# Kernel optimization log

Hardware: AMD Instinct MI355X
Metric: run time of the kernel (lower is better)

The kernel has to match this reference:

```python
"""One inference step of a hybrid diffusion / flow-matching backbone (DEPTH = 2 trunk layers).

Layer 0 (even): one combined input projection feeds two parallel head groups:
  A = differential softmax attention (4 heads, q/k halves of 64 dims, values of 128 dims,
      2-D axial rotary on latent tokens, per-head RMSNorm, (1 - lambda_init) scaling), and
  B = chunked spatial-gating MLP (4 groups x 128 channels, u * (W_s LN(v) + b) within 128-token chunks);
  their outputs are concatenated into one output projection.
Layer 1 (odd): C = short gated convolution y = W_out(B * conv3(C * W_in x)), centred depthwise width 3.
Every layer: adaLN shift/scale/gate from SiLU(c) (latent) or SiLU(c_ctx) (context), DeepNorm post-LN
  x <- LN(alpha * x + gate * f(x * (1 + scale) + shift)), followed by a squared-ReLU MLP (hidden 4*D_MODEL)
  with the same update rule.
Context tokens read only context tokens; latent queries of A attend in one softmax to all context keys
(cached, no position) plus all latent keys (with 2-D rotary). B and C treat context and latent as separate sequences.

Inputs:  x_prompt (BATCH, SEQ, D_MODEL), x_sample (DEC_BATCH, DEC_SEQ, D_MODEL),
         cache_k0 (DEC_BATCH, PAST_LEN, N_HEADS_A, 2, HEAD_DIM_A), cache_v0 (DEC_BATCH, PAST_LEN, N_HEADS_A, V_DIM_A),
         c (DEC_BATCH, D_MODEL), c_ctx (D_MODEL,), then the layer weights.
Outputs: (y_prompt (BATCH, SEQ, D_MODEL), y_sample (DEC_BATCH, DEC_SEQ, D_MODEL),
          new_k0 (BATCH, SEQ, N_HEADS_A, 2, HEAD_DIM_A), new_v0 (BATCH, SEQ, N_HEADS_A, V_DIM_A))
"""
import math
import jax, jax.numpy as jnp
from jax import lax

D_MODEL = 1024
BATCH = 32
SEQ = 256
DEPTH = 2
DEC_BATCH = 4
DEC_SEQ = 4096
PAST_LEN = 256

GRID_W = 64
N_HEADS_A = 4
HEAD_DIM_A = 64
V_DIM_A = 2 * HEAD_DIM_A
QK_WIDTH = N_HEADS_A * 2 * HEAD_DIM_A
WIDTH_A = N_HEADS_A * V_DIM_A
N_GROUPS_B = 4
CHUNK = 128
GROUP_DIM_B = 128
WIDTH_B = N_GROUPS_B * GROUP_DIM_B
IN_WIDTH_0 = 2 * QK_WIDTH + WIDTH_A + 2 * WIDTH_B
MIX_WIDTH_0 = WIDTH_A + WIDTH_B
WIDTH_C = D_MODEL
CONV_W = 3
D_FF = 4 * D_MODEL
ROPE_BASE = 10000.0
ROPE_PAIRS = HEAD_DIM_A // 4
LN_EPS = 1e-5
Q_BLOCK = 128
ALPHA = (2 * DEPTH) ** 0.25
BETA = (8 * DEPTH) ** -0.25
LAMBDA_INIT_0 = 0.8 - 0.6 * math.exp(-0.3 * 0)


def layer_norm(x, g, b):
    xf = x.astype(jnp.float32)
    mu = jnp.mean(xf, -1, keepdims=True)
    var = jnp.mean(jnp.square(xf - mu), -1, keepdims=True)
    return ((xf - mu) * lax.rsqrt(var + LN_EPS)).astype(x.dtype) * g + b


def layer_norm_plain(x):
    xf = x.astype(jnp.float32)
    mu = jnp.mean(xf, -1, keepdims=True)
    var = jnp.mean(jnp.square(xf - mu), -1, keepdims=True)
    return ((xf - mu) * lax.rsqrt(var + LN_EPS)).astype(x.dtype)


def rms_norm(x, g):
    xf = x.astype(jnp.float32)
    return (xf * lax.rsqrt(jnp.mean(jnp.square(xf), -1, keepdims=True) + LN_EPS)).astype(x.dtype) * g


def adaln(cvec, w_mod, b_mod):
    m = jax.nn.silu(cvec) @ w_mod + b_mod
    return [t[:, None, :] for t in jnp.split(m, 6, axis=-1)]


def grid_angles(n):
    rows = n // GRID_W
    row = jnp.repeat(jnp.arange(rows, dtype=jnp.float32), GRID_W)
    col = jnp.tile(jnp.arange(GRID_W, dtype=jnp.float32), rows)
    inv = 1.0 / (ROPE_BASE ** (jnp.arange(ROPE_PAIRS, dtype=jnp.float32) / ROPE_PAIRS))
    return row[:, None] * inv, col[:, None] * inv


def rotate(x, ang):
    cos = jnp.cos(ang)[:, None, None, :].astype(x.dtype)
    sin = jnp.sin(ang)[:, None, None, :].astype(x.dtype)
    x1, x2 = jnp.split(x, 2, axis=-1)
    return jnp.concatenate([x1 * cos - x2 * sin, x1 * sin + x2 * cos], axis=-1)


def axial_rope(x, ang_r, ang_c):
    half = HEAD_DIM_A // 2
    return jnp.concatenate([rotate(x[..., :half], ang_r), rotate(x[..., half:], ang_c)], axis=-1)


def diff_lambda(lq1, lk1, lq2, lk2, lambda_init):
    f = jnp.float32
    return (jnp.exp(jnp.sum(lq1.astype(f) * lk1.astype(f)))
            - jnp.exp(jnp.sum(lq2.astype(f) * lk2.astype(f))) + lambda_init)


def diff_attend(q, k, v, lam):
    s = jnp.einsum('bqhid,bkhid->bhiqk', q, k).astype(jnp.float32) * (HEAD_DIM_A ** -0.5)
    p = jax.nn.softmax(s, axis=-1)
    a = p[:, :, 0] - lam * p[:, :, 1]
    return jnp.einsum('bhqk,bkhv->bqhv', a.astype(v.dtype), v)


def blocked_diff_attend(q, k, v, lam):
    b, n = q.shape[:2]
    nb = n // Q_BLOCK
    qb = jnp.moveaxis(q.reshape(b, nb, Q_BLOCK, N_HEADS_A, 2, HEAD_DIM_A), 1, 0)
    ob = lax.map(lambda qi: diff_attend(qi, k, v, lam), qb)
    return jnp.moveaxis(ob, 0, 1).reshape(b, n, N_HEADS_A, V_DIM_A)


def ab_project(h, w_in):
    b, n, _ = h.shape
    q, k, v, u, g = jnp.split(h @ w_in, [QK_WIDTH, 2 * QK_WIDTH, 2 * QK_WIDTH + WIDTH_A,
                                         2 * QK_WIDTH + WIDTH_A + WIDTH_B], axis=-1)
    return (q.reshape(b, n, N_HEADS_A, 2, HEAD_DIM_A), k.reshape(b, n, N_HEADS_A, 2, HEAD_DIM_A),
            v.reshape(b, n, N_HEADS_A, V_DIM_A), u.reshape(b, n, N_GROUPS_B, GROUP_DIM_B),
            g.reshape(b, n, N_GROUPS_B, GROUP_DIM_B))


def chunk_sgu(u, v, sgu_w, sgu_b):
    b, n = u.shape[:2]
    vc = layer_norm_plain(v).reshape(b, n // CHUNK, CHUNK, N_GROUPS_B, GROUP_DIM_B)
    mixed = jnp.einsum('gpq,bcqgd->bcpgd', sgu_w, vc) + sgu_b.T[None, None, :, :, None]
    return u * mixed.reshape(b, n, N_GROUPS_B, GROUP_DIM_B)


def ab_output(attn, u, g, subln_g, sgu_w, sgu_b, w_out):
    b, n = attn.shape[:2]
    a = rms_norm(attn, subln_g) * (1.0 - LAMBDA_INIT_0)
    s = chunk_sgu(u, g, sgu_w, sgu_b)
    return jnp.concatenate([a.reshape(b, n, WIDTH_A), s.reshape(b, n, WIDTH_B)], axis=-1) @ w_out


def short_conv_mixer(h, w_in, conv_w, w_out):
    bg, cg, xt = jnp.split(h @ w_in, 3, axis=-1)
    z = cg * xt
    n = h.shape[1]
    pad = CONV_W // 2
    zp = jnp.pad(z, ((0, 0), (pad, pad), (0, 0)))
    y = zp[:, 0:n] * conv_w[0]
    for j in range(1, CONV_W):
        y = y + zp[:, j:j + n] * conv_w[j]
    return (bg * y) @ w_out


def sq_relu_mlp(h, w1, w2):
    return jnp.square(jax.nn.relu(h @ w1)) @ w2


def setup_inputs(seed: int = 0) -> dict:
    key = jax.random.key(seed)
    ks = iter(jax.random.split(key, 64))
    f = jnp.float32
    d = D_MODEL

    def nrm(shape, scale):
        return jax.random.normal(next(ks), shape, f) * scale

    return {
        'x_prompt': nrm((BATCH, SEQ, d), 1.0),
        'x_sample': nrm((DEC_BATCH, DEC_SEQ, d), 1.0),
        'cache_k0': nrm((DEC_BATCH, PAST_LEN, N_HEADS_A, 2, HEAD_DIM_A), 1.0),
        'cache_v0': nrm((DEC_BATCH, PAST_LEN, N_HEADS_A, V_DIM_A), 1.0),
        'c': nrm((DEC_BATCH, d), 1.0),
        'c_ctx': nrm((d,), 1.0),
        'w_mod0': nrm((d, 6 * d), d ** -0.5),
        'b_mod0': nrm((6 * d,), 0.02),
        'w_in0': nrm((d, IN_WIDTH_0), d ** -0.5),
        'lambda_q1_0': nrm((HEAD_DIM_A,), 0.1),
        'lambda_k1_0': nrm((HEAD_DIM_A,), 0.1),
        'lambda_q2_0': nrm((HEAD_DIM_A,), 0.1),
        'lambda_k2_0': nrm((HEAD_DIM_A,), 0.1),
        'subln_g0': 1.0 + nrm((V_DIM_A,), 0.02),
        'sgu_w0': nrm((N_GROUPS_B, CHUNK, CHUNK), CHUNK ** -0.5),
        'sgu_b0': 1.0 + nrm((N_GROUPS_B, CHUNK), 0.02),
        'w_out0': nrm((MIX_WIDTH_0, d), BETA * MIX_WIDTH_0 ** -0.5),
        'ln_mix_g0': 1.0 + nrm((d,), 0.02),
        'ln_mix_b0': nrm((d,), 0.02),
        'w_ff1_0': nrm((d, D_FF), d ** -0.5),
        'w_ff2_0': nrm((D_FF, d), BETA * D_FF ** -0.5),
        'ln_ff_g0': 1.0 + nrm((d,), 0.02),
        'ln_ff_b0': nrm((d,), 0.02),
        'w_mod1': nrm((d, 6 * d), d ** -0.5),
        'b_mod1': nrm((6 * d,), 0.02),
        'w_in1': nrm((d, 3 * WIDTH_C), d ** -0.5),
        'conv_w1': nrm((CONV_W, WIDTH_C), CONV_W ** -0.5),
        'w_out1': nrm((WIDTH_C, d), BETA * WIDTH_C ** -0.5),
        'ln_mix_g1': 1.0 + nrm((d,), 0.02),
        'ln_mix_b1': nrm((d,), 0.02),
        'w_ff1_1': nrm((d, D_FF), d ** -0.5),
        'w_ff2_1': nrm((D_FF, d), BETA * D_FF ** -0.5),
        'ln_ff_g1': 1.0 + nrm((d,), 0.02),
        'ln_ff_b1': nrm((d,), 0.02),
    }


def reference(x_prompt, x_sample, cache_k0, cache_v0, c, c_ctx,
              w_mod0, b_mod0, w_in0, lambda_q1_0, lambda_k1_0, lambda_q2_0, lambda_k2_0,
              subln_g0, sgu_w0, sgu_b0, w_out0, ln_mix_g0, ln_mix_b0, w_ff1_0, w_ff2_0,
              ln_ff_g0, ln_ff_b0,
              w_mod1, b_mod1, w_in1, conv_w1, w_out1, ln_mix_g1, ln_mix_b1, w_ff1_1, w_ff2_1,
              ln_ff_g1, ln_ff_b1):
    shared = ((w_mod0, b_mod0, ln_mix_g0, ln_mix_b0, w_ff1_0, w_ff2_0, ln_ff_g0, ln_ff_b0),
              (w_mod1, b_mod1, ln_mix_g1, ln_mix_b1, w_ff1_1, w_ff2_1, ln_ff_g1, ln_ff_b1))
    ang_r, ang_c = grid_angles(x_sample.shape[1])
    xp, xs = x_prompt, x_sample
    new_k0 = new_v0 = None
    for layer in range(DEPTH):
        w_mod, b_mod, g_mix, bt_mix, w_ff1, w_ff2, g_ff, bt_ff = shared[layer]
        sh_p, sc_p, ga_p, shf_p, scf_p, gaf_p = adaln(c_ctx[None, :], w_mod, b_mod)
        sh_s, sc_s, ga_s, shf_s, scf_s, gaf_s = adaln(c, w_mod, b_mod)
        hp = xp * (1.0 + sc_p) + sh_p
        hs = xs * (1.0 + sc_s) + sh_s
        if layer % 2 == 0:
            lam = diff_lambda(lambda_q1_0, lambda_k1_0, lambda_q2_0, lambda_k2_0, LAMBDA_INIT_0)
            qp, kp, vp, up, gp = ab_project(hp, w_in0)
            out_p = ab_output(diff_attend(qp, kp, vp, lam), up, gp, subln_g0, sgu_w0, sgu_b0, w_out0)
            new_k0, new_v0 = kp, vp
            qs, ks_, vs, us, gs = ab_project(hs, w_in0)
            qs = axial_rope(qs, ang_r, ang_c)
            k_all = jnp.concatenate([cache_k0, axial_rope(ks_, ang_r, ang_c)], axis=1)
            v_all = jnp.concatenate([cache_v0, vs], axis=1)
            out_s = ab_output(blocked_diff_attend(qs, k_all, v_all, lam), us, gs,
                              subln_g0, sgu_w0, sgu_b0, w_out0)
        else:
            out_p = short_conv_mixer(hp, w_in1, conv_w1, w_out1)
            out_s = short_conv_mixer(hs, w_in1, conv_w1, w_out1)
        xp = layer_norm(ALPHA * xp + ga_p * out_p, g_mix, bt_mix)
        xs = layer_norm(ALPHA * xs + ga_s * out_s, g_mix, bt_mix)
        fp = sq_relu_mlp(xp * (1.0 + scf_p) + shf_p, w_ff1, w_ff2)
        fs = sq_relu_mlp(xs * (1.0 + scf_s) + shf_s, w_ff1, w_ff2)
        xp = layer_norm(ALPHA * xp + gaf_p * fp, g_ff, bt_ff)
        xs = layer_norm(ALPHA * xs + gaf_s * fs, g_ff, bt_ff)
    return (xp, xs, new_k0, new_v0)
```

## Files before the change

kernel.hip:

```cpp
#include <hip/hip_runtime.h>
#include <hip/hip_cooperative_groups.h>
#include <hip/hip_bf16.h>
#include <cstdio>
#include <cstdint>
namespace cg = cooperative_groups;

#ifndef MK_PER_PHASE
#define MK_PER_PHASE 0
#endif

constexpr int DM = 1024, MP = 8192, MS = 16384, MT = MP + MS;
constexpr int NCOND = 5, MODW = 6 * DM;
constexpr int IN0 = 2560, IN1 = 3072, DFF = 4096;
constexpr float ALPHA_F = 1.4142135623730951f;
constexpr float LN_EPS_F = 1e-5f;
constexpr float LAMBDA_INIT = 0.2f;
constexpr int MHALF = MT / 2;

constexpr size_t WS_MOD  = 0;
constexpr size_t WS_CTL  = 246272;
constexpr size_t WS_CK   = 262144;
constexpr size_t WS_CV   = WS_CK + 1048576;
constexpr size_t WS_WIN0 = WS_CV + 1048576;
constexpr size_t WS_WOUT0 = WS_WIN0 + (size_t)IN0 * DM * 2;
constexpr size_t WS_WFF1_0 = WS_WOUT0 + (size_t)DM * DM * 2;
constexpr size_t WS_WFF2_0 = WS_WFF1_0 + (size_t)DFF * DM * 2;
constexpr size_t WS_WIN1 = WS_WFF2_0 + (size_t)DFF * DM * 2;
constexpr size_t WS_WOUT1 = WS_WIN1 + (size_t)IN1 * DM * 2;
constexpr size_t WS_WFF1_1 = WS_WOUT1 + (size_t)DM * DM * 2;
constexpr size_t WS_WFF2_1 = WS_WFF1_1 + (size_t)DFF * DM * 2;
constexpr size_t WS_HB   = WS_WFF2_1 + (size_t)DFF * DM * 2;
constexpr size_t WS_R1   = WS_HB + (size_t)MT * DM * 2;
constexpr size_t WS_END  = WS_R1 + (size_t)MT * IN1 * 2;
static_assert(WS_END <= 268435456ull, "workspace budget (256 MiB)");
static_assert((size_t)MHALF * DFF * 2 <= (size_t)MT * IN1 * 2, "hidden half fits R1");
constexpr int LDS_BYTES = 131072 + 4096;

__device__ __forceinline__ int opaque_tid() { int t = threadIdx.x; asm volatile("" : "+v"(t)); return t; }
namespace pg8 {
#define PG8_LAS __attribute__((address_space(3)))
typedef unsigned short bf16_t;
typedef short bf16x8 __attribute__((ext_vector_type(8)));
typedef float f32x4 __attribute__((ext_vector_type(4)));
typedef unsigned u32x4 __attribute__((ext_vector_type(4)));
constexpr int BM = 256, BK = 64, HALF = 128, HTB = HALF * BK * 2  , STAGE_BYTES = 8 * HTB, NXCD = 8, WGM = 8;

__host__ __device__ __forceinline__ int lds_byte(int r, int c) { const int st = (r >> 4) * 2 + (c >> 5), rr = r & 15, cc = c & 31, ob = rr * 64 + cc * 2; return st * 1024 + (ob ^ (((ob >> 9) & 1) << 5)); }
__host__ __device__ __forceinline__ void stage_rc(int b, int& R, int& C) { const int st = b / 1024, sb = b % 1024, swz = sb ^ (((sb >> 9) & 1) << 5); R = (st >> 1) * 16 + swz / 64; C = (st & 1) * 32 + (swz % 64) / 2; }
__host__ __device__ __forceinline__ int perm32(int rho) { const int n = rho >> 4, i = rho & 15; return 8 * (i >> 2) + 4 * n + (i & 3); }

struct Unit { int pm, pn; };
struct Gemm { const bf16_t* A; const bf16_t* Bt; int M, N, K; };

struct StaticOrder {
    int nM, nN, nwg, G, c;
    __host__ __device__ void init(int M, int N, int G_, int c_) { nM = M / BM; nN = N / BM; nwg = nM * nN; G = G_; c = c_; }
    __host__ __device__ bool next(int i, Unit& u) const {
        const long L = (long)i * G + c; if (L >= nwg) return false;
        int wgid = (int)L; { const int q = nwg / NXCD, r = nwg % NXCD, xcd = wgid % NXCD, off = wgid / NXCD; wgid = (xcd < r ? xcd * (q + 1) : r * (q + 1) + (xcd - r) * q) + off; }
        const int nig = WGM * nN, gid = wgid / nig, fm = gid * WGM, gsz = (nM - fm) < WGM ? (nM - fm) : WGM;
        u.pm = fm + ((wgid % nig) % gsz); u.pn = (wgid % nig) / gsz; return true;
    }
    __device__ __forceinline__ void a_ready(const Unit&) const {}
    __device__ __forceinline__ void done(const Unit&) const {}
};
__device__ __forceinline__ unsigned cvt_pk_bf16(float lo, float hi) { unsigned r; asm volatile("v_cvt_pk_bf16_f32 %0, %1, %2" : "=v"(r) : "v"(lo), "v"(hi)); return r; }
typedef float f32x2 __attribute__((ext_vector_type(2)));
typedef unsigned u32x2 __attribute__((ext_vector_type(2)));
struct EpiInProj0 {
    static constexpr bool PERM = false, AFTER_DRAIN = false;
    bf16_t* O; float* newk; float* newv;
    __device__ __forceinline__ void operator()(const f32x4 (&acc)[2][2][4][2], const Unit& u, int wr, int wc, int fr, int fq) const {
        const int t = u.pn >> 1;
        bf16_t* base = O + (size_t)t * ((size_t)MT * 512);
        const int colt = (u.pn & 1) * 256 + wc * 32 + 4 * fq;
        const bool rope = (t <= 1) && (u.pm >= MP / 256);
        float* f32o = (u.pm < MP / 256) ? (t == 1 ? newk : (t == 2 ? newv : nullptr)) : nullptr;
        float inv[4];
#pragma unroll
        for (int e = 0; e < 4; ++e) inv[e] = __builtin_amdgcn_exp2f(-(float)(4 * fq + e) * (13.287712379549449f / 16.0f));
#pragma unroll
        for (int ai = 0; ai < 2; ++ai)
#pragma unroll
            for (int m = 0; m < 4; ++m) {
                const int row = u.pm * BM + ai * HALF + wr * 64 + m * 16 + fr;
                f32x4 v[2][2];
#pragma unroll
                for (int bj = 0; bj < 2; ++bj) { v[bj][0] = acc[ai][bj][m][0]; v[bj][1] = acc[ai][bj][m][1]; }
                if (rope) {
                    const int tok = (row - MP) & 4095; const float pos = (float)((wc & 1) ? (tok & 63) : (tok >> 6));
                    f32x4 cs, sn;
#pragma unroll
                    for (int e = 0; e < 4; ++e) { const float a = pos * inv[e]; cs[e] = __cosf(a); sn[e] = __sinf(a); }
#pragma unroll
                    for (int bj = 0; bj < 2; ++bj) { const f32x4 x1 = v[bj][0], x2 = v[bj][1]; v[bj][0] = x1 * cs - x2 * sn; v[bj][1] = x1 * sn + x2 * cs; }
                }
                bf16_t* rowp = base + (size_t)row * 512 + colt;
#pragma unroll
                for (int bj = 0; bj < 2; ++bj)
#pragma unroll
                    for (int n = 0; n < 2; ++n) { u32x2 w; w.x = cvt_pk_bf16(v[bj][n][0], v[bj][n][1]); w.y = cvt_pk_bf16(v[bj][n][2], v[bj][n][3]); *(u32x2*)(rowp + bj * HALF + n * 16) = w; }
                if (f32o) { float* fp = f32o + (size_t)row * 512 + colt;
#pragma unroll
                    for (int bj = 0; bj < 2; ++bj)
#pragma unroll
                        for (int n = 0; n < 2; ++n) *(f32x4*)(fp + bj * HALF + n * 16) = v[bj][n]; }
            }
    }
};
struct EpiResid {
    static constexpr bool PERM = false, AFTER_DRAIN = false;
    const float* xp; const float* xs; float* out; const float* gate; int pm_off;
    __device__ __forceinline__ void operator()(const f32x4 (&acc)[2][2][4][2], const Unit& u, int wr, int wc, int fr, int fq) const {
        const int pm = u.pm + pm_off; const int cond = pm < MP / 256 ? 0 : 1 + ((pm - MP / 256) >> 4);
        const int col0 = u.pn * BM + wc * 32 + 4 * fq; const float* g = gate + (size_t)cond * MODW + col0;
        f32x4 gv[2][2];
#pragma unroll
        for (int bj = 0; bj < 2; ++bj)
#pragma unroll
            for (int n = 0; n < 2; ++n) gv[bj][n] = *(const f32x4*)(g + bj * HALF + n * 16);
#pragma unroll
        for (int ai = 0; ai < 2; ++ai)
#pragma unroll
            for (int m = 0; m < 4; ++m) {
                const int row = pm * BM + ai * HALF + wr * 64 + m * 16 + fr;
                const float* xin = (row < MP ? xp + (size_t)row * DM : xs + (size_t)(row - MP) * DM) + col0; float* op = out + (size_t)row * DM + col0;
#pragma unroll
                for (int bj = 0; bj < 2; ++bj)
#pragma unroll
                    for (int n = 0; n < 2; ++n) { const f32x4 x = *(const f32x4*)(xin + bj * HALF + n * 16); *(f32x4*)(op + bj * HALF + n * 16) = x * ALPHA_F + gv[bj][n] * acc[ai][bj][m][n]; }
            }
    }
};
template <int ACT> struct EpiAct {
    static constexpr bool PERM = true, AFTER_DRAIN = false;
    bf16_t* O; int ldc;
    __device__ __forceinline__ void operator()(const f32x4 (&acc)[2][2][4][2], const Unit& u, int wr, int wc, int fr, int fq) const {
        const int row0 = u.pm * BM + wr * 64 + fr; const int col0 = u.pn * BM + wc * 32 + 8 * fq;
#pragma unroll
        for (int ai = 0; ai < 2; ++ai)
#pragma unroll
            for (int m = 0; m < 4; ++m) { bf16_t* rowp = O + (size_t)(row0 + ai * HALF + m * 16) * ldc + col0;
#pragma unroll
                for (int bj = 0; bj < 2; ++bj) { f32x4 v0 = acc[ai][bj][m][0], v1 = acc[ai][bj][m][1];
                    if (ACT == 1) { v0 = __builtin_elementwise_max(v0, (f32x4){0.f, 0.f, 0.f, 0.f}); v1 = __builtin_elementwise_max(v1, (f32x4){0.f, 0.f, 0.f, 0.f}); v0 = v0 * v0; v1 = v1 * v1; }
                    u32x4 w; w.x = cvt_pk_bf16(v0[0], v0[1]); w.y = cvt_pk_bf16(v0[2], v0[3]); w.z = cvt_pk_bf16(v1[0], v1[1]); w.w = cvt_pk_bf16(v1[2], v1[3]);
                    *(u32x4*)(rowp + bj * HALF) = w; } }
    }
};
template <class Epi, class Sched, bool ALIGN_EPI = false, bool SP2 = false>
__device__ __forceinline__ void gemm_phase(PG8_LAS unsigned char* lds, const Gemm g, const Sched& S, const Epi& E) {
    const int tid = opaque_tid(), wid = __builtin_amdgcn_readfirstlane(tid >> 6), lane = tid & 63, wr = wid >> 2, wc = wid & 3, fr = lane & 15, fq = lane >> 4;
    const int K = g.K, nt = K / BK;
    unsigned voffA[2], voffB[2];
#pragma unroll
    for (int i = 0; i < 2; ++i) { int R, C; stage_rc(tid * 16 + i * 8192, R, C); const int Rb = Epi::PERM ? ((R & ~31) + perm32(R & 31)) : R;
        voffA[i] = (unsigned)(R * K + C) * 2u; voffB[i] = (unsigned)(Rb * K + C) * 2u; }
    const size_t kstep = (size_t)(BK * 2);
    const size_t hstep = (size_t)HALF * K * 2;
    const size_t tstep = 2 * hstep;
    const unsigned ldsw = (unsigned)wid * 1024u;
    const int aoff = lds_byte(wr * 64 + fr, fq * 8), boff = lds_byte(wc * 32 + fr, fq * 8);
#define PG8_SA(b, h) (((b) * 2 + (h)) * HTB)
#define PG8_SB(b, h) ((4 + (b) * 2 + (h)) * HTB)
#define PG8_STAGE(bufoff, gbase, voff) do { _Pragma("unroll") for (int _i = 0; _i < 2; ++_i) \
        __builtin_amdgcn_global_load_lds((const unsigned*)((const char*)(gbase) + (voff)[_i]), (PG8_LAS unsigned*)(lds + (bufoff) + ldsw + _i * 8192), 16, 0, 0); } while (0)
#define PG8_LDA(dst, b, h) do { _Pragma("unroll") for (int m = 0; m < 4; ++m) _Pragma("unroll") for (int k = 0; k < 2; ++k) dst[m][k] = *(const PG8_LAS bf16x8*)(lds + PG8_SA(b, h) + aoff + m * 2048 + k * 1024); } while (0)
#define PG8_LDB(dst, b, h) do { _Pragma("unroll") for (int n = 0; n < 2; ++n) _Pragma("unroll") for (int k = 0; k < 2; ++k) dst[n][k] = *(const PG8_LAS bf16x8*)(lds + PG8_SB(b, h) + boff + n * 2048 + k * 1024); } while (0)
#define PG8_MMA(ai, bj, At, Bt) do { __builtin_amdgcn_s_setprio(1); _Pragma("unroll") for (int m = 0; m < 4; ++m) _Pragma("unroll") for (int n = 0; n < 2; ++n) _Pragma("unroll") for (int k = 0; k < 2; ++k) \
        acc[ai][bj][m][n] = __builtin_amdgcn_mfma_f32_16x16x32_bf16(Bt[n][k], At[m][k], acc[ai][bj][m][n], 0, 0, 0); __builtin_amdgcn_s_setprio(0); } while (0)
#define PG8_WAIT_V(n) asm volatile("s_waitcnt vmcnt(" #n ")" ::: "memory")
#define PG8_WAIT_L(n) asm volatile("s_waitcnt lgkmcnt(" #n ")" ::: "memory")
#define PG8_BAR __builtin_amdgcn_s_barrier()
#define PG8_SCHED __builtin_amdgcn_sched_barrier(0)
    Unit cur, nxt; int ui = 0;
    if (!S.next(0, cur)) return;
    f32x4 acc[2][2][4][2];
#pragma unroll
    for (int a = 0; a < 2; ++a)
#pragma unroll
        for (int b = 0; b < 2; ++b)
#pragma unroll
            for (int m = 0; m < 4; ++m)
#pragma unroll
                for (int n = 0; n < 2; ++n) acc[a][b][m][n] = (f32x4){0.f, 0.f, 0.f, 0.f};
    bf16x8 At[4][2], B0[2][2], B1[2][2];
    const char* cA = (const char*)g.A + (size_t)cur.pm * tstep; const char* cB = (const char*)g.Bt + (size_t)cur.pn * tstep;
    S.a_ready(cur);
    if constexpr (SP2) {
        PG8_STAGE(PG8_SB(0, 0), cB, voffB); PG8_STAGE(PG8_SB(0, 1), cB + hstep, voffB); PG8_STAGE(PG8_SA(0, 0), cA, voffA); PG8_STAGE(PG8_SA(0, 1), cA + hstep, voffA);
        if (wr == 1) PG8_BAR;
        PG8_WAIT_V(2); PG8_BAR;
        PG8_STAGE(PG8_SB(1, 0), cB + kstep, voffB); PG8_STAGE(PG8_SA(1, 0), cA + kstep, voffA); PG8_STAGE(PG8_SB(1, 1), cB + hstep + kstep, voffB);
        PG8_WAIT_V(6); PG8_BAR;
    } else {
        PG8_STAGE(PG8_SB(0, 0), cB, voffB); PG8_STAGE(PG8_SA(0, 0), cA, voffA); PG8_STAGE(PG8_SB(0, 1), cB + hstep, voffB); PG8_STAGE(PG8_SA(0, 1), cA + hstep, voffA);
        if (wr == 1) PG8_BAR;
        PG8_WAIT_V(4); PG8_BAR;
        PG8_STAGE(PG8_SB(1, 0), cB + kstep, voffB); PG8_STAGE(PG8_SA(1, 0), cA + kstep, voffA); PG8_STAGE(PG8_SB(1, 1), cB + hstep + kstep, voffB);
        PG8_WAIT_V(6); PG8_BAR;
    }
    for (;;) {
        const bool has_next = S.next(ui + 1, nxt);
        const char* nA = has_next ? (const char*)g.A + (size_t)nxt.pm * tstep : cA; const char* nB = has_next ? (const char*)g.Bt + (size_t)nxt.pn * tstep : cB;
        for (int t = 0; t < nt; t += 2) {
            const bool last = (t == nt - 2);
// ... 336 lines not shown

__device__ __forceinline__ void p0_prologue(const Args& a, char* lds) {
    const int tid = opaque_tid(), wid = tid >> 6, lane = tid & 63, G = gridDim.x;
    float* scr = (float*)(lds + wid * 8704);
    if (blockIdx.x < 96) p0_adaln_item(a, blockIdx.x, (float*)(lds + 73728), (float*)(lds + 73728 + 20480), tid);
    const int gw = blockIdx.x * 8 + wid, NGW = G * 8;
    constexpr int I_IN0 = 16 * (IN0 / 32), I_OUT = 16 * 32, I_FF1 = 16 * (DFF / 32), I_FF2 = 64 * 32, I_IN1 = 16 * (IN1 / 32);
    constexpr int NITEMS = I_IN0 + I_OUT + I_FF1 + I_FF2 + I_IN1 + I_OUT + I_FF1 + I_FF2;
    constexpr int PASS1_PER_WAVE = 5;
    const int n_late = (G > 96) ? (G - 96) * 8 : 0, pass1 = n_late * PASS1_PER_WAVE < NITEMS ? n_late * PASS1_PER_WAVE : NITEMS;
#pragma unroll 1
    for (int pass = 0; pass < 2; ++pass) {
        int it0, it1, stride, first;
        if (pass == 0) { it0 = 0; it1 = pass1; stride = n_late; first = (int)blockIdx.x >= 96 ? (gw - 96 * 8) : it1; }
        else { it0 = pass1; it1 = NITEMS; stride = NGW; first = gw; }
        if (stride <= 0) continue;
#pragma unroll 1
        for (int it = it0 + first; it < it1; it += stride) {
        int r = it;
        if (r < I_IN0) { p0_transpose_item(a.in[8], DM, IN0, (bf16_t*)(a.ws + WS_WIN0), scr, r, lane); continue; } r -= I_IN0;
        if (r < I_OUT) { p0_transpose_item(a.in[16], DM, DM, (bf16_t*)(a.ws + WS_WOUT0), scr, r, lane); continue; } r -= I_OUT;
        if (r < I_FF1) { p0_transpose_item(a.in[19], DM, DFF, (bf16_t*)(a.ws + WS_WFF1_0), scr, r, lane); continue; } r -= I_FF1;
        if (r < I_FF2) { p0_transpose_item(a.in[20], DFF, DM, (bf16_t*)(a.ws + WS_WFF2_0), scr, r, lane); continue; } r -= I_FF2;
        if (r < I_IN1) { p0_transpose_item(a.in[25], DM, IN1, (bf16_t*)(a.ws + WS_WIN1), scr, r, lane); continue; } r -= I_IN1;
        if (r < I_OUT) { p0_transpose_item(a.in[27], DM, DM, (bf16_t*)(a.ws + WS_WOUT1), scr, r, lane); continue; } r -= I_OUT;
        if (r < I_FF1) { p0_transpose_item(a.in[30], DM, DFF, (bf16_t*)(a.ws + WS_WFF1_1), scr, r, lane); continue; } r -= I_FF1;
        p0_transpose_item(a.in[31], DFF, DM, (bf16_t*)(a.ws + WS_WFF2_1), scr, r, lane);
            }
    }
    for (int i = blockIdx.x * 512 + tid; i < 2 * 131072 / 2; i += G * 512) {
        const bool isk = i < 65536; const int j = isk ? i : i - 65536;
        const float* src = (isk ? a.in[2] : a.in[3]) + (size_t)j * 8;
        const f32x4v x0 = *(const f32x4v*)src, x1 = *(const f32x4v*)(src + 4);
        u32x4v o; o.x = pk2(x0[0], x0[1]); o.y = pk2(x0[2], x0[3]); o.z = pk2(x1[0], x1[1]); o.w = pk2(x1[2], x1[3]);
        *(u32x4v*)((bf16_t*)(a.ws + (isk ? WS_CK : WS_CV)) + (size_t)j * 8) = o;
    }
    if (blockIdx.x == G - 1 && wid == 7) {
        const float s1 = wave_sum(a.in[9][lane] * a.in[10][lane]), s2 = wave_sum(a.in[11][lane] * a.in[12][lane]);
        if (lane == 0) ((float*)(a.ws + WS_MOD))[2 * NCOND * MODW] = __expf(s1) - __expf(s2) + LAMBDA_INIT;
    }
}
__device__ __forceinline__ void p_modulate0(const Args& a) {
    const int tid = opaque_tid(), wid = tid >> 6, lane = tid & 63;
    const float* mod = (const float*)(a.ws + WS_MOD); bf16_t* HB = (bf16_t*)(a.ws + WS_HB);
    for (int row = blockIdx.x * 8 + wid; row < MT; row += gridDim.x * 8) {
        const float* xr = x_in_row(a, row) + 4 * lane; const float* mc = mod + (size_t)row_cond(row) * MODW + 4 * lane;
        unsigned long long* o8 = (unsigned long long*)(HB + (size_t)row * DM) + lane;
#pragma unroll
        for (int j = 0; j < 4; ++j) { const f32x4v x = *(const f32x4v*)(xr + 256 * j), sh = *(const f32x4v*)(mc + 256 * j), sc = *(const f32x4v*)(mc + DM + 256 * j);
            const f32x4v h = x * (sc + 1.f) + sh; o8[64 * j] = (unsigned long long)pk2(h[0], h[1]) | ((unsigned long long)pk2(h[2], h[3]) << 32); }
    }
}
template <bool WRITE_H>
__device__ __forceinline__ void p_layernorm(float* X, const float* __restrict__ g, const float* __restrict__ b, const float* __restrict__ modn, bf16_t* HB) {
    const int tid = opaque_tid(), wid = tid >> 6, lane = tid & 63;
    for (int row = blockIdx.x * 8 + wid; row < MT; row += gridDim.x * 8) {
        float* xr = X + (size_t)row * DM + 4 * lane;
        f32x4v v[4]; float s = 0.f;
#pragma unroll
        for (int j = 0; j < 4; ++j) { v[j] = *(const f32x4v*)(xr + 256 * j); s += (v[j][0] + v[j][1]) + (v[j][2] + v[j][3]); }
        const float mean = wave_sum(s) * (1.f / DM); float s2 = 0.f;
#pragma unroll
        for (int j = 0; j < 4; ++j) { v[j] = v[j] - mean; s2 += (v[j][0] * v[j][0] + v[j][1] * v[j][1]) + (v[j][2] * v[j][2] + v[j][3] * v[j][3]); }
        const float rstd = 1.f / sqrtf(wave_sum(s2) * (1.f / DM) + LN_EPS_F);
        const float* mc = WRITE_H ? modn + (size_t)row_cond(row) * MODW + 4 * lane : nullptr;
        unsigned long long* o8 = WRITE_H ? (unsigned long long*)(HB + (size_t)row * DM) + lane : nullptr;
#pragma unroll
        for (int j = 0; j < 4; ++j) { const f32x4v gg = *(const f32x4v*)(g + 4 * lane + 256 * j), bb = *(const f32x4v*)(b + 4 * lane + 256 * j);
            const f32x4v y = v[j] * rstd * gg + bb; *(f32x4v*)(xr + 256 * j) = y;
            if (WRITE_H) { const f32x4v sh = *(const f32x4v*)(mc + 256 * j), sc = *(const f32x4v*)(mc + DM + 256 * j); const f32x4v h = y * (sc + 1.f) + sh;
                o8[64 * j] = (unsigned long long)pk2(h[0], h[1]) | ((unsigned long long)pk2(h[2], h[3]) << 32); } }
    }
}
__device__ __forceinline__ void p_conv(const Args& a) {
    const int tid = opaque_tid(), wid = tid >> 6, lane = tid & 63;
    const bf16_t* R = (const bf16_t*)(a.ws + WS_R1); bf16_t* MIX = (bf16_t*)(a.ws + WS_HB); const float* cw = a.in[26];
    for (int row = blockIdx.x * 8 + wid; row < MT; row += gridDim.x * 8) {
        const int pos = row < MP ? (row & 255) : ((row - MP) & 4095), len = row < MP ? 256 : 4096;
        const bool hasl = pos > 0, hasr = pos < len - 1;
#pragma unroll
        for (int j = 0; j < 2; ++j) {
            const int c8 = (lane + 64 * j) * 8; const bf16_t* p = R + (size_t)row * IN1 + c8;
            const u32x4v bg = *(const u32x4v*)p, c1 = *(const u32x4v*)(p + 1024), x1 = *(const u32x4v*)(p + 2048);
            u32x4v c0 = {0, 0, 0, 0}, x0 = c0, c2 = c0, x2 = c0;
            if (hasl) { c0 = *(const u32x4v*)(p - IN1 + 1024); x0 = *(const u32x4v*)(p - IN1 + 2048); }
            if (hasr) { c2 = *(const u32x4v*)(p + IN1 + 1024); x2 = *(const u32x4v*)(p + IN1 + 2048); }
            const f32x4v w0a = *(const f32x4v*)(cw + c8), w0b = *(const f32x4v*)(cw + c8 + 4), w1a = *(const f32x4v*)(cw + DM + c8), w1b = *(const f32x4v*)(cw + DM + c8 + 4),
                         w2a = *(const f32x4v*)(cw + 2 * DM + c8), w2b = *(const f32x4v*)(cw + 2 * DM + c8 + 4);
            u32x4v o;
#pragma unroll
            for (int e = 0; e < 4; ++e) {
                const float w0l = e < 2 ? w0a[2 * e] : w0b[2 * e - 4], w0h = e < 2 ? w0a[2 * e + 1] : w0b[2 * e - 3];
                const float w1l = e < 2 ? w1a[2 * e] : w1b[2 * e - 4], w1h = e < 2 ? w1a[2 * e + 1] : w1b[2 * e - 3];
                const float w2l = e < 2 ? w2a[2 * e] : w2b[2 * e - 4], w2h = e < 2 ? w2a[2 * e + 1] : w2b[2 * e - 3];
                const float yl = bf_lo(c0[e]) * bf_lo(x0[e]) * w0l + bf_lo(c1[e]) * bf_lo(x1[e]) * w1l + bf_lo(c2[e]) * bf_lo(x2[e]) * w2l;
                const float yh = bf_hi(c0[e]) * bf_hi(x0[e]) * w0h + bf_hi(c1[e]) * bf_hi(x1[e]) * w1h + bf_hi(c2[e]) * bf_hi(x2[e]) * w2h;
                o[e] = pk2(bf_lo(bg[e]) * yl, bf_hi(bg[e]) * yh);
            }
            *(u32x4v*)(MIX + (size_t)row * DM + c8) = o;
        }
    }
}
__device__ __forceinline__ void p_attention(const Args& a, char* lds) {
    const int tid = opaque_tid(), wid = tid >> 6, lane = tid & 63, r32 = lane & 31, hi = lane >> 5;
    const bf16_t* QB = (const bf16_t*)(a.ws + WS_R1); const bf16_t* KB = QB + (size_t)MT * 512; const bf16_t* VB = KB + (size_t)MT * 512;
    const bf16_t* CK = (const bf16_t*)(a.ws + WS_CK); const bf16_t* CV = (const bf16_t*)(a.ws + WS_CV);
    bf16_t* MIX = (bf16_t*)(a.ws + WS_HB);
    const float lam = ((const float*)(a.ws + WS_MOD))[2 * NCOND * MODW];
    float* o0s = a.out + (((size_t)blockIdx.x * 8 + wid) * 64 + lane) * 64;
    const float* subg = a.in[13];
    for (int ui = blockIdx.x; ui < 256 + 128; ui += gridDim.x) {
        int qrow0, h, ncache, NT; const bf16_t *Kc, *Vc, *Kn, *Vn;
        if (ui < 256) {
            const int xcd = ui & 7, slot = ui >> 3, bh = xcd * 2 + (slot >> 4), qb = slot & 15, b = bh >> 2; h = bh & 3;
            qrow0 = MP + b * 4096 + qb * 256; ncache = 4; NT = 68;
            Kc = CK + (size_t)(b * 256) * 512; Vc = CV + (size_t)(b * 256) * 512; Kn = KB + (size_t)(MP + b * 4096) * 512; Vn = VB + (size_t)(MP + b * 4096) * 512;
        } else { const int p = ui - 256, b = p >> 2; h = p & 3; qrow0 = b * 256; ncache = 0; NT = 4;
            Kn = KB + (size_t)(b * 256) * 512; Vn = VB + (size_t)(b * 256) * 512; Kc = Kn; Vc = Vn; }
        const bf16_t* Qw = QB + (size_t)(qrow0 + wid * 32 + r32) * 512 + h * 128 + hi * 8;
        f32x16 o[4];
        att::attn_half(o, Qw, Kc + h * 128, Vc + h * 128, Kn + h * 128, Vn + h * 128, ncache, NT, lds);
        { float* op = o0s; asm volatile("" : "+v"(op));
#pragma unroll
        for (int d = 0; d < 4; ++d)
// ... 45 lines not shown
            for (int e = 0; e < 8; ++e) s += f[e];
            s += __shfl_xor(s, 1); s += __shfl_xor(s, 2); s += __shfl_xor(s, 4); s += __shfl_xor(s, 8);
            const float mean = s * (1.f / 128.f); float q2 = 0.f;
#pragma unroll
            for (int e = 0; e < 8; ++e) { f[e] -= mean; q2 += f[e] * f[e]; }
            q2 += __shfl_xor(q2, 1); q2 += __shfl_xor(q2, 2); q2 += __shfl_xor(q2, 4); q2 += __shfl_xor(q2, 8);
            const float rstd = 1.f / sqrtf(q2 * (1.f / 128.f) + LN_EPS_F);
#pragma unroll
            for (int e = 0; e < 8; ++e) VT[(d0 + e) * 136 + tok] = (bf16_t)(pk2(f[e] * rstd, 0.f) & 0xffffu);
        }
        __syncthreads();
        const int pbase = (wid & 3) * 32, dbase = (wid >> 2) * 64;
        f32x16 acc[2] = {f32x16{}, f32x16{}};
#pragma unroll
        for (int ks = 0; ks < 8; ++ks) {
            const bf16x8v bw = *(const bf16x8v*)(Wl + (pbase + r32) * 136 + ks * 16 + hi * 8);
#pragma unroll
            for (int ds = 0; ds < 2; ++ds) { const bf16x8v av = *(const bf16x8v*)(VT + (dbase + ds * 32 + r32) * 136 + ks * 16 + hi * 8);
                acc[ds] = __builtin_amdgcn_mfma_f32_32x32x16_bf16(av, bw, acc[ds], 0, 0, 0); }
        }
        const int p = pbase + r32; const float bias = sb[g * 128 + p];
        const bf16_t* up = UB + (size_t)(row0 + p) * 512 + g * 128; bf16_t* mo = MIX + (size_t)(row0 + p) * DM + 512 + g * 128;
#pragma unroll
        for (int ds = 0; ds < 2; ++ds)
#pragma unroll
            for (int rq = 0; rq < 4; ++rq) { const int d = dbase + ds * 32 + 8 * rq + 4 * hi;
                const u32x2v uu = *(const u32x2v*)(up + d);
                u32x2v o; o.x = pk2(bf_lo(uu.x) * (acc[ds][4 * rq] + bias), bf_hi(uu.x) * (acc[ds][4 * rq + 1] + bias));
                o.y = pk2(bf_lo(uu.y) * (acc[ds][4 * rq + 2] + bias), bf_hi(uu.y) * (acc[ds][4 * rq + 3] + bias));
                *(u32x2v*)(mo + d) = o; }
    }
}
constexpr int NPHASE = 20;
#ifndef PHMASK
#define PHMASK 0xfffff
#endif
#define PM(i) ((PHMASK >> (i)) & 1)
#ifndef PROBE_REP
#define PROBE_REP 0
#endif
#define NREP(i) (1 + ((PROBE_REP >> (i)) & 1))
__global__ void __launch_bounds__(512, 2) mega_fwd(Args a) {
    extern __shared__ __attribute__((aligned(16))) unsigned char lds_raw[];
    char* lds = (char*)lds_raw;
    PG8_LAS unsigned char* glds = (PG8_LAS unsigned char*)lds_raw;
    cg::grid_group grid = cg::this_grid();
    volatile LAS unsigned* MISC = (volatile LAS unsigned*)(glds + 131072);
    if (threadIdx.x < 16) MISC[threadIdx.x] = 0u;
    __syncthreads();
    unsigned* const barw = (unsigned*)(a.ws + WS_CTL);
    XcdBarrier xbar; xbar.bar = barw; xbar.x = 0; xbar.st = nullptr;
    const int lo = a.ph_lo, hi = a.ph_hi, G = gridDim.x, bx = blockIdx.x;
    float* const mod = (float*)(a.ws + WS_MOD);
    float* const X = a.out;
    bf16_t* const HB = (bf16_t*)(a.ws + WS_HB);
    bf16_t* const R1 = (bf16_t*)(a.ws + WS_R1);
#define IN(k) (lo <= (k) && (k) < hi)
#define SEAM(k) do { if (IN(k) && IN((k) + 1)) { xcd_barrier(xbar); if ((PROBE_REP >> 20) & 1) xcd_barrier(xbar); } } while (0)
    int ph = 0;
    for (int rep = 0; rep < NREP(0); ++rep) { if (PM(0) && IN(ph)) p0_prologue(a, lds); __syncthreads(); }
    if (IN(ph) && bx == 0) for (int i = threadIdx.x; i < XCD_BAR_WORDS; i += 512) __hip_atomic_store(barw + i, 0u, __ATOMIC_RELAXED, __HIP_MEMORY_SCOPE_AGENT);
    if (IN(ph) && IN(ph + 1)) { grid.sync();
        xbar = xcd_barrier_post(barw, MISC + 8); }
    ++ph;
    for (int rep = 0; rep < NREP(1); ++rep) if (PM(1) && IN(ph)) p_modulate0(a);
    SEAM(ph); ++ph;
#pragma unroll 1
    for (int layer = 0; layer < 2; ++layer) {
        const float* lmod = mod + (size_t)layer * NCOND * MODW;
        const bf16_t* w_in = (const bf16_t*)(a.ws + (layer ? WS_WIN1 : WS_WIN0)); const bf16_t* w_out = (const bf16_t*)(a.ws + (layer ? WS_WOUT1 : WS_WOUT0));
        const bf16_t* w_ff1 = (const bf16_t*)(a.ws + (layer ? WS_WFF1_1 : WS_WFF1_0)); const bf16_t* w_ff2 = (const bf16_t*)(a.ws + (layer ? WS_WFF2_1 : WS_WFF2_0));
        const float* g_mix = a.in[layer ? 28 : 17]; const float* b_mix = a.in[layer ? 29 : 18]; const float* g_ff = a.in[layer ? 32 : 21]; const float* b_ff = a.in[layer ? 33 : 22];
        for (int rep = 0; rep < NREP(2); ++rep) if (IN(ph)) {
            if (PM(2) && layer == 0) { pg8::Gemm g{HB, w_in, MT, IN0, DM}; pg8::StaticOrder S; S.init(MT, IN0, G, bx);
                pg8::EpiInProj0 E{R1, a.out + (size_t)MT * DM, a.out + (size_t)MT * DM + (size_t)MP * 512};
                pg8::gemm_phase<pg8::EpiInProj0, pg8::StaticOrder, true, true>(glds, g, S, E);
            } else if (PM(3) && layer == 1) { pg8::Gemm g{HB, w_in, MT, IN1, DM}; pg8::StaticOrder S; S.init(MT, IN1, G, bx);
                pg8::EpiAct<0> E{R1, IN1};
                pg8::gemm_phase<pg8::EpiAct<0>, pg8::StaticOrder, true, true>(glds, g, S, E); }
        }
        SEAM(ph); ++ph;
        if (IN(ph)) { if (layer == 0) { for (int rep = 0; rep < NREP(4); ++rep) { if (PM(4)) p_attention(a, lds); } for (int rep = 0; rep < NREP(5); ++rep) { if (PM(5)) p_sgu(a, lds); } } else for (int rep = 0; rep < NREP(6); ++rep) { if (PM(6)) p_conv(a); } }
        SEAM(ph); ++ph;
        if (PM(7) && IN(ph)) { pg8::Gemm g{HB, w_out, MT, DM, DM}; pg8::StaticOrder S; S.init(MT, DM, G, bx);
            pg8::EpiResid E{layer == 0 ? a.in[0] : X, layer == 0 ? a.in[1] : X + (size_t)MP * DM, X, lmod + 2 * DM, 0};
            pg8::gemm_phase<pg8::EpiResid, pg8::StaticOrder, true, true>(glds, g, S, E); }
        SEAM(ph); ++ph;
        if (PM(8) && IN(ph)) p_layernorm<true>(X, g_mix, b_mix, lmod + 3 * DM, HB);
        SEAM(ph); ++ph;
#pragma unroll 1
        for (int half = 0; half < 2; ++half) {
            for (int rep = 0; rep < NREP(9); ++rep) if (PM(9) && IN(ph)) { pg8::Gemm g{HB + (size_t)half * MHALF * DM, w_ff1, MHALF, DFF, DM}; pg8::StaticOrder S; S.init(MHALF, DFF, G, bx);
                pg8::EpiAct<1> E{R1, DFF};
                pg8::gemm_phase<pg8::EpiAct<1>, pg8::StaticOrder, true, true>(glds, g, S, E); }
            SEAM(ph); ++ph;
            if (PM(10) && IN(ph)) { pg8::Gemm g{R1, w_ff2, MHALF, DM, DFF}; pg8::StaticOrder S; S.init(MHALF, DM, G, bx);
                pg8::EpiResid E{X, X + (size_t)MP * DM, X, lmod + 5 * DM, half * (MHALF / 256)};
                pg8::gemm_phase<pg8::EpiResid, pg8::StaticOrder, true, true>(glds, g, S, E); }
            SEAM(ph); ++ph;
        }
        if (PM(11) && IN(ph)) { if (layer == 0) p_layernorm<true>(X, g_ff, b_ff, mod + (size_t)NCOND * MODW, HB); else p_layernorm<false>(X, g_ff, b_ff, nullptr, nullptr); }
        if (layer == 0) SEAM(ph);
        ++ph;
    }
#undef IN
#undef SEAM
}

extern "C" void kernel_launch(void* const* d_in, const int* in_sizes, int n_in, void* d_out, int out_size, void* d_ws, size_t ws_size, hipStream_t stream) {
    static int ready = 0;
    if (ready == 0) {
        if (n_in != 34 || ws_size < WS_END) { fprintf(stderr, "kernel_launch: built for 34 inputs and >= %zu bytes of workspace; got n_in %d ws %zu\n", (size_t)WS_END, n_in, ws_size); ready = -1; return; }
        if (hipFuncSetAttribute((const void*)mega_fwd, hipFuncAttributeMaxDynamicSharedMemorySize, LDS_BYTES) != hipSuccess) { fprintf(stderr, "kernel_launch: hipFuncSetAttribute failed\n"); ready = -1; return; }
        int dev = 0, cus = 0, per_cu = 0;
        hipGetDevice(&dev); hipDeviceGetAttribute(&cus, hipDeviceAttributeMultiprocessorCount, dev);
        hipOccupancyMaxActiveBlocksPerMultiprocessor(&per_cu, (const void*)mega_fwd, 512, LDS_BYTES);
        if (cus * per_cu < 256) { fprintf(stderr, "kernel_launch: resident capacity %d x %d < 256 workgroups\n", cus, per_cu); ready = -1; return; }
        ready = 1;
    }
    if (ready < 0) return;
    Args a{};
    for (int i = 0; i < 34; ++i) a.in[i] = (const float*)d_in[i];
    a.out = (float*)d_out; a.ws = (unsigned char*)d_ws;
#if MK_PER_PHASE
    for (int p = 0; p < NPHASE; ++p) { a.ph_lo = p; a.ph_hi = p + 1; hipLaunchKernelGGL(mega_fwd, dim3(256), dim3(512), LDS_BYTES, stream, a); }
#else
    a.ph_lo = 0; a.ph_hi = NPHASE;
    void* args[] = {&a};
    hipError_t e = hipLaunchCooperativeKernel((const void*)mega_fwd, dim3(256), dim3(512), args, LDS_BYTES, stream);
    if (e != hipSuccess) fprintf(stderr, "cooperative launch failed: %s\n", hipGetErrorString(e));
#endif
}
```

Before: 2.016 ms.

## Split-K the FF2 GEMM across idle workgroups and keep residual stream in bf16

The FF2 down-projection is now split along K: 192 workgroups each compute a full output tile over the first 3072 of K, while the remaining 64 helper workgroups compute the last 1024 of K into an fp32 partial buffer, which the following layernorm adds back in. The first half's final layernorm is moved into the second half's FF1 phase, removing a separate pass. The residual stream is stored as bf16 (YB/XB) instead of fp32, cutting epilogue and layernorm memory traffic at some cost in precision. The new split depends on exactly 256 workgroups and on the partial buffer fitting in workspace.

```diff
diff --git a/kernel.hip b/kernel.hip
--- a/kernel.hip
+++ b/kernel.hip
@@ -50,7 +50,7 @@
 __host__ __device__ __forceinline__ int perm32(int rho) { const int n = rho >> 4, i = rho & 15; return 8 * (i >> 2) + 4 * n + (i & 3); }
 
 struct Unit { int pm, pn; };
-struct Gemm { const bf16_t* A; const bf16_t* Bt; int M, N, K; };
+struct Gemm { const bf16_t* A; const bf16_t* Bt; int M, N, K, ld; };
 
 struct StaticOrder {
     int nM, nN, nwg, G, c;
@@ -109,26 +109,38 @@
     }
 };
 struct EpiResid {
-    static constexpr bool PERM = false, AFTER_DRAIN = false;
-    const float* xp; const float* xs; float* out; const float* gate; int pm_off;
+    static constexpr bool PERM = true, AFTER_DRAIN = false;
+    const float* xp; const float* xs; const bf16_t* xb; bf16_t* yout; const float* gate; int pm_off; float* P; int helper;
     __device__ __forceinline__ void operator()(const f32x4 (&acc)[2][2][4][2], const Unit& u, int wr, int wc, int fr, int fq) const {
         const int pm = u.pm + pm_off; const int cond = pm < MP / 256 ? 0 : 1 + ((pm - MP / 256) >> 4);
-        const int col0 = u.pn * BM + wc * 32 + 4 * fq; const float* g = gate + (size_t)cond * MODW + col0;
+        const int col0 = u.pn * BM + wc * 32 + 8 * fq; const float* g = gate + (size_t)cond * MODW + col0;
         f32x4 gv[2][2];
 #pragma unroll
         for (int bj = 0; bj < 2; ++bj)
 #pragma unroll
-            for (int n = 0; n < 2; ++n) gv[bj][n] = *(const f32x4*)(g + bj * HALF + n * 16);
+            for (int n = 0; n < 2; ++n) gv[bj][n] = *(const f32x4*)(g + bj * HALF + n * 4);
 #pragma unroll
         for (int ai = 0; ai < 2; ++ai)
 #pragma unroll
             for (int m = 0; m < 4; ++m) {
                 const int row = pm * BM + ai * HALF + wr * 64 + m * 16 + fr;
-                const float* xin = (row < MP ? xp + (size_t)row * DM : xs + (size_t)(row - MP) * DM) + col0; float* op = out + (size_t)row * DM + col0;
-#pragma unroll
-                for (int bj = 0; bj < 2; ++bj)
-#pragma unroll
-                    for (int n = 0; n < 2; ++n) { const f32x4 x = *(const f32x4*)(xin + bj * HALF + n * 16); *(f32x4*)(op + bj * HALF + n * 16) = x * ALPHA_F + gv[bj][n] * acc[ai][bj][m][n]; }
+                if (helper) { float* pp = P + (size_t)(row - pm_off * BM) * DM + col0;
+#pragma unroll
+                    for (int bj = 0; bj < 2; ++bj)
+#pragma unroll
+                        for (int n = 0; n < 2; ++n) *(f32x4*)(pp + bj * HALF + n * 4) = gv[bj][n] * acc[ai][bj][m][n];
+                } else {
+                    bf16_t* op = yout + (size_t)row * DM + col0;
+#pragma unroll
+                    for (int bj = 0; bj < 2; ++bj) { f32x4 x0, x1;
+                        if (xb) { const u32x4 w = *(const u32x4*)(xb + (size_t)row * DM + col0 + bj * HALF);
+                            x0 = (f32x4){__uint_as_float(w.x << 16), __uint_as_float(w.x & 0xffff0000u), __uint_as_float(w.y << 16), __uint_as_float(w.y & 0xffff0000u)};
+                            x1 = (f32x4){__uint_as_float(w.z << 16), __uint_as_float(w.z & 0xffff0000u), __uint_as_float(w.w << 16), __uint_as_float(w.w & 0xffff0000u)};
+                        } else { const float* xin = (row < MP ? xp + (size_t)row * DM : xs + (size_t)(row - MP) * DM) + col0 + bj * HALF; x0 = *(const f32x4*)xin; x1 = *(const f32x4*)(xin + 4); }
+                        const f32x4 y0 = x0 * ALPHA_F + gv[bj][0] * acc[ai][bj][m][0], y1 = x1 * ALPHA_F + gv[bj][1] * acc[ai][bj][m][1];
+                        u32x4 o; o.x = cvt_pk_bf16(y0[0], y0[1]); o.y = cvt_pk_bf16(y0[2], y0[3]); o.z = cvt_pk_bf16(y1[0], y1[1]); o.w = cvt_pk_bf16(y1[2], y1[3]);
+                        *(u32x4*)(op + bj * HALF) = o; }
+                }
             }
     }
 };
@@ -148,10 +160,20 @@
                     *(u32x4*)(rowp + bj * HALF) = w; } }
     }
 };
+
+struct SplitOrder {
+    int c;
+    __device__ __forceinline__ bool next(int i, Unit& u) const {
+        if (c < 192) { if (i > 0) return false; StaticOrder s; s.init(MHALF, DM, 192, c); return s.next(0, u); }
+        if (i >= 3) return false; const int t = 3 * (c - 192) + i; u.pm = t >> 2; u.pn = t & 3; return true;
+    }
+    __device__ __forceinline__ void a_ready(const Unit&) const {}
+    __device__ __forceinline__ void done(const Unit&) const {}
+};
 template <class Epi, class Sched, bool ALIGN_EPI = false, bool SP2 = false>
 __device__ __forceinline__ void gemm_phase(PG8_LAS unsigned char* lds, const Gemm g, const Sched& S, const Epi& E) {
     const int tid = opaque_tid(), wid = __builtin_amdgcn_readfirstlane(tid >> 6), lane = tid & 63, wr = wid >> 2, wc = wid & 3, fr = lane & 15, fq = lane >> 4;
-    const int K = g.K, nt = K / BK;
+    const int K = g.ld, nt = g.K / BK;
     unsigned voffA[2], voffB[2];
 #pragma unroll
     for (int i = 0; i < 2; ++i) { int R, C; stage_rc(tid * 16 + i * 8192, R, C); const int Rb = Epi::PERM ? ((R & ~31) + perm32(R & 31)) : R;
@@ -594,24 +616,30 @@
     }
 }
 template <bool WRITE_H>
-__device__ __forceinline__ void p_layernorm(float* X, const float* __restrict__ g, const float* __restrict__ b, const float* __restrict__ modn, bf16_t* HB) {
+__device__ __forceinline__ void p_layernorm(const bf16_t* __restrict__ Y, const float* __restrict__ g, const float* __restrict__ b, const float* __restrict__ modn, bf16_t* HB, bf16_t* XB, float* OUT,
+                                            int row0, int nrows, const float* __restrict__ P) {
     const int tid = opaque_tid(), wid = tid >> 6, lane = tid & 63;
-    for (int row = blockIdx.x * 8 + wid; row < MT; row += gridDim.x * 8) {
-        float* xr = X + (size_t)row * DM + 4 * lane;
+    for (int row = row0 + blockIdx.x * 8 + wid; row < row0 + nrows; row += gridDim.x * 8) {
+        const bf16_t* yr = Y + (size_t)row * DM + 8 * lane; const float* pr = P ? P + (size_t)(row - row0) * DM + 8 * lane : nullptr;
         f32x4v v[4]; float s = 0.f;
 #pragma unroll
-        for (int j = 0; j < 4; ++j) { v[j] = *(const f32x4v*)(xr + 256 * j); s += (v[j][0] + v[j][1]) + (v[j][2] + v[j][3]); }
+        for (int j = 0; j < 2; ++j) { const u32x4v w = *(const u32x4v*)(yr + 512 * j);
+            v[2 * j] = (f32x4v){bf_lo(w.x), bf_hi(w.x), bf_lo(w.y), bf_hi(w.y)}; v[2 * j + 1] = (f32x4v){bf_lo(w.z), bf_hi(w.z), bf_lo(w.w), bf_hi(w.w)};
+            if (pr) { v[2 * j] += *(const f32x4v*)(pr + 512 * j); v[2 * j + 1] += *(const f32x4v*)(pr + 512 * j + 4); } }
+#pragma unroll
+        for (int j = 0; j < 4; ++j) s += (v[j][0] + v[j][1]) + (v[j][2] + v[j][3]);
         const float mean = wave_sum(s) * (1.f / DM); float s2 = 0.f;
 #pragma unroll
         for (int j = 0; j < 4; ++j) { v[j] = v[j] - mean; s2 += (v[j][0] * v[j][0] + v[j][1] * v[j][1]) + (v[j][2] * v[j][2] + v[j][3] * v[j][3]); }
         const float rstd = 1.f / sqrtf(wave_sum(s2) * (1.f / DM) + LN_EPS_F);
-        const float* mc = WRITE_H ? modn + (size_t)row_cond(row) * MODW + 4 * lane : nullptr;
-        unsigned long long* o8 = WRITE_H ? (unsigned long long*)(HB + (size_t)row * DM) + lane : nullptr;
-#pragma unroll
-        for (int j = 0; j < 4; ++j) { const f32x4v gg = *(const f32x4v*)(g + 4 * lane + 256 * j), bb = *(const f32x4v*)(b + 4 * lane + 256 * j);
-            const f32x4v y = v[j] * rstd * gg + bb; *(f32x4v*)(xr + 256 * j) = y;
-            if (WRITE_H) { const f32x4v sh = *(const f32x4v*)(mc + 256 * j), sc = *(const f32x4v*)(mc + DM + 256 * j); const f32x4v h = y * (sc + 1.f) + sh;
-                o8[64 * j] = (unsigned long long)pk2(h[0], h[1]) | ((unsigned long long)pk2(h[2], h[3]) << 32); } }
+        const float* mc = WRITE_H ? modn + (size_t)row_cond(row) * MODW + 8 * lane : nullptr;
+#pragma unroll
+        for (int j = 0; j < 2; ++j) { const int c = 8 * lane + 512 * j;
+            const f32x4v y0 = v[2 * j] * rstd * *(const f32x4v*)(g + c) + *(const f32x4v*)(b + c), y1 = v[2 * j + 1] * rstd * *(const f32x4v*)(g + c + 4) + *(const f32x4v*)(b + c + 4);
+            if (XB) { u32x4v o; o.x = pk2(y0[0], y0[1]); o.y = pk2(y0[2], y0[3]); o.z = pk2(y1[0], y1[1]); o.w = pk2(y1[2], y1[3]); *(u32x4v*)(XB + (size_t)row * DM + c) = o; }
+            if (OUT) { *(f32x4v*)(OUT + (size_t)row * DM + c) = y0; *(f32x4v*)(OUT + (size_t)row * DM + c + 4) = y1; }
+            if (WRITE_H) { const f32x4v h0 = y0 * (*(const f32x4v*)(mc + DM + 512 * j) + 1.f) + *(const f32x4v*)(mc + 512 * j), h1 = y1 * (*(const f32x4v*)(mc + DM + 512 * j + 4) + 1.f) + *(const f32x4v*)(mc + 512 * j + 4);
+                u32x4v o; o.x = pk2(h0[0], h0[1]); o.y = pk2(h0[2], h0[3]); o.z = pk2(h1[0], h1[1]); o.w = pk2(h1[2], h1[3]); *(u32x4v*)(HB + (size_t)row * DM + c) = o; } }
     }
 }
 __device__ __forceinline__ void p_conv(const Args& a) {
@@ -763,7 +791,8 @@
     XcdBarrier xbar; xbar.bar = barw; xbar.x = 0; xbar.st = nullptr;
     const int lo = a.ph_lo, hi = a.ph_hi, G = gridDim.x, bx = blockIdx.x;
     float* const mod = (float*)(a.ws + WS_MOD);
-    float* const X = a.out;
+    bf16_t* const YB = (bf16_t*)a.out;
+    bf16_t* const XB = YB + (size_t)MT * DM;
     bf16_t* const HB = (bf16_t*)(a.ws + WS_HB);
     bf16_t* const R1 = (bf16_t*)(a.ws + WS_R1);
 #define IN(k) (lo <= (k) && (k) < hi)
@@ -783,34 +812,42 @@
         const bf16_t* w_ff1 = (const bf16_t*)(a.ws + (layer ? WS_WFF1_1 : WS_WFF1_0)); const bf16_t* w_ff2 = (const bf16_t*)(a.ws + (layer ? WS_WFF2_1 : WS_WFF2_0));
         const float* g_mix = a.in[layer ? 28 : 17]; const float* b_mix = a.in[layer ? 29 : 18]; const float* g_ff = a.in[layer ? 32 : 21]; const float* b_ff = a.in[layer ? 33 : 22];
         for (int rep = 0; rep < NREP(2); ++rep) if (IN(ph)) {
-            if (PM(2) && layer == 0) { pg8::Gemm g{HB, w_in, MT, IN0, DM}; pg8::StaticOrder S; S.init(MT, IN0, G, bx);
+            if (PM(2) && layer == 0) { pg8::Gemm g{HB, w_in, MT, IN0, DM, DM}; pg8::StaticOrder S; S.init(MT, IN0, G, bx);
                 pg8::EpiInProj0 E{R1, a.out + (size_t)MT * DM, a.out + (size_t)MT * DM + (size_t)MP * 512};
                 pg8::gemm_phase<pg8::EpiInProj0, pg8::StaticOrder, true, true>(glds, g, S, E);
-            } else if (PM(3) && layer == 1) { pg8::Gemm g{HB, w_in, MT, IN1, DM}; pg8::StaticOrder S; S.init(MT, IN1, G, bx);
+            } else if (PM(3) && layer == 1) { pg8::Gemm g{HB, w_in, MT, IN1, DM, DM}; pg8::StaticOrder S; S.init(MT, IN1, G, bx);
                 pg8::EpiAct<0> E{R1, IN1};
                 pg8::gemm_phase<pg8::EpiAct<0>, pg8::StaticOrder, true, true>(glds, g, S, E); }
         }
         SEAM(ph); ++ph;
         if (IN(ph)) { if (layer == 0) { for (int rep = 0; rep < NREP(4); ++rep) { if (PM(4)) p_attention(a, lds); } for (int rep = 0; rep < NREP(5); ++rep) { if (PM(5)) p_sgu(a, lds); } } else for (int rep = 0; rep < NREP(6); ++rep) { if (PM(6)) p_conv(a); } }
         SEAM(ph); ++ph;
-        if (PM(7) && IN(ph)) { pg8::Gemm g{HB, w_out, MT, DM, DM}; pg8::StaticOrder S; S.init(MT, DM, G, bx);
-            pg8::EpiResid E{layer == 0 ? a.in[0] : X, layer == 0 ? a.in[1] : X + (size_t)MP * DM, X, lmod + 2 * DM, 0};
+        if (PM(7) && IN(ph)) { pg8::Gemm g{HB, w_out, MT, DM, DM, DM}; pg8::StaticOrder S; S.init(MT, DM, G, bx);
+            pg8::EpiResid E{a.in[0], a.in[1], layer == 0 ? nullptr : XB, YB, lmod + 2 * DM, 0, nullptr, 0};
             pg8::gemm_phase<pg8::EpiResid, pg8::StaticOrder, true, true>(glds, g, S, E); }
         SEAM(ph); ++ph;
-        if (PM(8) && IN(ph)) p_layernorm<true>(X, g_mix, b_mix, lmod + 3 * DM, HB);
+        if (PM(8) && IN(ph)) p_layernorm<true>(YB, g_mix, b_mix, lmod + 3 * DM, HB, XB, nullptr, 0, MT, nullptr);
         SEAM(ph); ++ph;
+        float* const Pbuf = (float*)(a.ws + WS_R1 + (size_t)MHALF * DFF * 2);
+        const float* const modnext = layer == 0 ? mod + (size_t)NCOND * MODW : nullptr;
+        bf16_t* const Y2 = layer == 0 ? YB : HB;
 #pragma unroll 1
         for (int half = 0; half < 2; ++half) {
-            for (int rep = 0; rep < NREP(9); ++rep) if (PM(9) && IN(ph)) { pg8::Gemm g{HB + (size_t)half * MHALF * DM, w_ff1, MHALF, DFF, DM}; pg8::StaticOrder S; S.init(MHALF, DFF, G, bx);
-                pg8::EpiAct<1> E{R1, DFF};
-                pg8::gemm_phase<pg8::EpiAct<1>, pg8::StaticOrder, true, true>(glds, g, S, E); }
+            if (IN(ph)) {
+                if (half == 1 && PM(11)) {
+                    if (layer == 0) p_layernorm<true>(Y2, g_ff, b_ff, modnext, HB, XB, nullptr, 0, MHALF, Pbuf); else p_layernorm<false>(Y2, g_ff, b_ff, nullptr, nullptr, nullptr, a.out, 0, MHALF, Pbuf); }
+                for (int rep = 0; rep < NREP(9); ++rep) if (PM(9)) { pg8::Gemm g{HB + (size_t)half * MHALF * DM, w_ff1, MHALF, DFF, DM, DM}; pg8::StaticOrder S; S.init(MHALF, DFF, G, bx);
+                    pg8::EpiAct<1> E{R1, DFF};
+                    pg8::gemm_phase<pg8::EpiAct<1>, pg8::StaticOrder, true, true>(glds, g, S, E); }
+            }
             SEAM(ph); ++ph;
-            if (PM(10) && IN(ph)) { pg8::Gemm g{R1, w_ff2, MHALF, DM, DFF}; pg8::StaticOrder S; S.init(MHALF, DM, G, bx);
-                pg8::EpiResid E{X, X + (size_t)MP * DM, X, lmod + 5 * DM, half * (MHALF / 256)};
-                pg8::gemm_phase<pg8::EpiResid, pg8::StaticOrder, true, true>(glds, g, S, E); }
+            if (PM(10) && IN(ph)) { const int helper = bx >= 192; const int koff = helper ? 3072 : 0;
+                pg8::Gemm g{R1 + koff, w_ff2 + koff, MHALF, DM, helper ? 1024 : 3072, DFF}; pg8::SplitOrder S{bx};
+                pg8::EpiResid E{nullptr, nullptr, XB, Y2, lmod + 5 * DM, half * (MHALF / 256), Pbuf, helper};
+                pg8::gemm_phase<pg8::EpiResid, pg8::SplitOrder, true, true>(glds, g, S, E); }
             SEAM(ph); ++ph;
         }
-        if (PM(11) && IN(ph)) { if (layer == 0) p_layernorm<true>(X, g_ff, b_ff, mod + (size_t)NCOND * MODW, HB); else p_layernorm<false>(X, g_ff, b_ff, nullptr, nullptr); }
+        if (PM(11) && IN(ph)) { if (layer == 0) p_layernorm<true>(Y2, g_ff, b_ff, modnext, HB, XB, nullptr, MHALF, MHALF, Pbuf); else p_layernorm<false>(Y2, g_ff, b_ff, nullptr, nullptr, nullptr, a.out, MHALF, MHALF, Pbuf); }
         if (layer == 0) SEAM(ph);
         ++ph;
     }
```

Measured after the change: 1.905 ms. 1.06x faster.
